# Kernel optimization log

Measured on AMD Instinct MI355X. Metric: run time of the kernel, lower is better.

Reference implementation:

```python
"""One inference step (DEPTH layers) of a hybrid decoder trunk serving a prompt group and a sample group with the same weights.

Trunk: even layers = parallel head groups of a multi-scale causal pooling mixer (A) and a chunked causal spatial-gating MLP (B) behind one combined input projection and one output projection; odd layers = short gated convolution mixer (C). Every mixer branch carries its own SiLU gate path (Mamba-style widening, no separate channel mixer). Every layer then cross-attends (4 heads) into 256 memory tokens. Pre-RMSNorm, plain residual adds, final RMSNorm. No positional encoding (all mixers are position-aware by construction).

Inputs:
  x_prompt    (BATCH, SEQ, D_MODEL)          prompt tokens, positions 0..SEQ-1
  x_sample    (DEC_BATCH, DEC_SEQ, D_MODEL)  new tokens at positions PAST_LEN..PAST_LEN+DEC_SEQ-1
  mem_prompt  (BATCH, N_MEM, D_MODEL)        memory tokens of the prompt group
  state_pool  (N_EVEN, DEC_BATCH, POOL_CTX, W_A)   last 15 pooling-input rows per even layer
  state_conv  (N_ODD, DEC_BATCH, CONV_CTX, W_C)    last 2 convolution-input rows per odd layer
  cache_mem_k (DEPTH, DEC_BATCH, N_MEM, XA_HEADS, XA_HD)  memory keys per layer
  cache_mem_v (DEPTH, DEC_BATCH, N_MEM, XA_HEADS, XA_HD)  memory values per layer
  followed by the weights.
N_EVEN = (DEPTH + 1) // 2, N_ODD = DEPTH // 2.

Output tuple:
  y_prompt          (BATCH, SEQ, D_MODEL)
  y_sample          (DEC_BATCH, DEC_SEQ, D_MODEL)
  new_pool_prompt   (N_EVEN, BATCH, POOL_CTX, W_A)
  new_pool_sample   (N_EVEN, DEC_BATCH, POOL_CTX, W_A)
  new_conv_prompt   (N_ODD, BATCH, CONV_CTX, W_C)
  new_conv_sample   (N_ODD, DEC_BATCH, CONV_CTX, W_C)
  new_sgu_v_sample  (N_EVEN, DEC_BATCH, DEC_SEQ, W_B)   normalised v rows opening the new 128-chunk
  new_mem_k_prompt  (DEPTH, BATCH, N_MEM, XA_HEADS, XA_HD)
  new_mem_v_prompt  (DEPTH, BATCH, N_MEM, XA_HEADS, XA_HD)
"""
import jax, jax.numpy as jnp
from jax import lax

D_MODEL = 1024
BATCH = 8
SEQ = 2048
DEPTH = 4
DEC_BATCH = 128
DEC_SEQ = 1
PAST_LEN = 16384

W_A = D_MODEL
W_B = D_MODEL
W_C = 2 * D_MODEL
POOL_WINDOWS = (2, 4, 8, 16)
POOL_GROUPS = 4
POOL_GW = W_A // POOL_GROUPS
POOL_CTX = 15
SGU_GROUPS = 4
SGU_GW = W_B // SGU_GROUPS
CHUNK = 128
CONV_WIDTH = 3
CONV_CTX = CONV_WIDTH - 1
N_MEM = 256
XA_HEADS = 4
XA_HD = D_MODEL // XA_HEADS
EPS = 1e-6


def rms_norm(x, g):
    xf = x.astype(jnp.float32)
    y = xf * lax.rsqrt(jnp.mean(xf * xf, axis=-1, keepdims=True) + EPS)
    return (y * g.astype(jnp.float32)).astype(x.dtype)


def causal_multi_pool(ext, n_new, pos0):
    """ext: (b, POOL_CTX + n_new, W_A), context rows then new rows.
    Returns trailing-window mean minus the token for the n_new rows, per channel group."""
    n_ctx = ext.shape[1] - n_new
    cs = jnp.cumsum(ext.astype(jnp.float32), axis=1)
    cs = jnp.pad(cs, ((0, 0), (1, 0), (0, 0)))
    pos = pos0 + jnp.arange(n_new)
    outs = []
    for g, w in enumerate(POOL_WINDOWS):
        sl = slice(g * POOL_GW, (g + 1) * POOL_GW)
        hi = cs[:, n_ctx + 1:n_ctx + 1 + n_new, sl]
        lo = cs[:, n_ctx + 1 - w:n_ctx + 1 - w + n_new, sl]
        cnt = jnp.minimum(pos + 1, w).astype(jnp.float32)[None, :, None]
        outs.append((hi - lo) / cnt)
    mean = jnp.concatenate(outs, axis=-1)
    return (mean - ext[:, n_ctx:].astype(jnp.float32)).astype(ext.dtype)


def chunk_spatial_mix(v, w_s, b_s):
    """v: (b, L, W_B); sequence starts on a chunk boundary. Causal per-chunk position mixing per head group."""
    b, L, _ = v.shape
    n_chunks = -(-L // CHUNK)
    lp = n_chunks * CHUNK
    vp = jnp.pad(v, ((0, 0), (0, lp - L), (0, 0))).reshape(b, n_chunks, CHUNK, SGU_GROUPS, SGU_GW)
    mask = jnp.tril(jnp.ones((CHUNK, CHUNK), dtype=bool))
    w = jnp.where(mask[None], w_s, jnp.zeros_like(w_s))
    mixed = jnp.einsum('gts,bnsgc->bntgc', w, vp) + b_s.T[None, None, :, :, None]
    return mixed.reshape(b, lp, W_B)[:, :L]


def pool_sgu_mixer(h, pool_buf, pos0, w_in, pool_maps, pool_scale, sgu_w, sgu_b, sgu_g, w_out):
    """h: (b, L, D). Returns mixer output, new pooling buffer, normalised v rows."""
    b, L, _ = h.shape
    z = h @ w_in
    xa = z[..., :W_A]
    ga = z[..., W_A:2 * W_A]
    u = z[..., 2 * W_A:2 * W_A + W_B]
    v = z[..., 2 * W_A + W_B:2 * W_A + 2 * W_B]
    gb = z[..., 2 * W_A + 2 * W_B:]
    ext = jnp.concatenate([pool_buf, xa], axis=1)
    pooled = causal_multi_pool(ext, L, pos0).reshape(b, L, POOL_GROUPS, POOL_GW)
    ya = jnp.einsum('blgc,gcd->blgd', pooled, pool_maps).reshape(b, L, W_A) * pool_scale
    ya = ya * jax.nn.silu(ga)
    vn = rms_norm(v, sgu_g)
    yb = u * chunk_spatial_mix(vn, sgu_w, sgu_b) * jax.nn.silu(gb)
    out = jnp.concatenate([ya, yb], axis=-1) @ w_out
    return out, ext[:, -POOL_CTX:], vn


def short_conv_mixer(h, conv_buf, w_in, conv_w, w_out):
    """h: (b, L, D). y = W_out(B * conv3(C * x) * silu(g))."""
    L = h.shape[1]
    z = h @ w_in
    bg = z[..., :W_C]
    cg = z[..., W_C:2 * W_C]
    xc = z[..., 2 * W_C:3 * W_C]
    g = z[..., 3 * W_C:]
    ext = jnp.concatenate([conv_buf, cg * xc], axis=1)
    y = conv_w[0] * ext[:, 0:L] + conv_w[1] * ext[:, 1:L + 1] + conv_w[2] * ext[:, 2:L + 2]
    out = (bg * y * jax.nn.silu(g)) @ w_out
    return out, ext[:, -CONV_CTX:]


def memory_kv(mem, g, w_k, w_v):
    b, m, _ = mem.shape
    mn = rms_norm(mem, g)
    k = (mn @ w_k).reshape(b, m, XA_HEADS, XA_HD)
    v = (mn @ w_v).reshape(b, m, XA_HEADS, XA_HD)
    return k, v


def cross_attend(h, k, v, w_q, w_o):
    b, L, _ = h.shape
    q = (h @ w_q).reshape(b, L, XA_HEADS, XA_HD)
    s = jnp.einsum('blhd,bmhd->bhlm', q, k).astype(jnp.float32) * (XA_HD ** -0.5)
    p = jax.nn.softmax(s, axis=-1).astype(v.dtype)
    o = jnp.einsum('bhlm,bmhd->blhd', p, v).reshape(b, L, D_MODEL)
    return o @ w_o


def setup_inputs(seed: int = 0) -> dict:
    key = jax.random.key(seed)
    ks = jax.random.split(key, 26)
    n_even = (DEPTH + 1) // 2
    n_odd = DEPTH // 2

    def nrm(k, shape, scale=1.0):
        return jax.random.normal(k, shape, jnp.float32) * scale

    return {
        "x_prompt": nrm(ks[0], (BATCH, SEQ, D_MODEL)),
        "x_sample": nrm(ks[1], (DEC_BATCH, DEC_SEQ, D_MODEL)),
        "mem_prompt": nrm(ks[2], (BATCH, N_MEM, D_MODEL)),
        "state_pool": nrm(ks[3], (n_even, DEC_BATCH, POOL_CTX, W_A)),
        "state_conv": nrm(ks[4], (n_odd, DEC_BATCH, CONV_CTX, W_C)),
        "cache_mem_k": nrm(ks[5], (DEPTH, DEC_BATCH, N_MEM, XA_HEADS, XA_HD)),
        "cache_mem_v": nrm(ks[6], (DEPTH, DEC_BATCH, N_MEM, XA_HEADS, XA_HD)),
        "norm_mix_g": 1.0 + nrm(ks[7], (DEPTH, D_MODEL), 0.05),
        "norm_xattn_g": 1.0 + nrm(ks[8], (DEPTH, D_MODEL), 0.05),
        "norm_mem_g": 1.0 + nrm(ks[9], (DEPTH, D_MODEL), 0.05),
        "w_in_ab": nrm(ks[10], (n_even, D_MODEL, 2 * W_A + 3 * W_B), D_MODEL ** -0.5),
        "pool_maps": nrm(ks[11], (n_even, POOL_GROUPS, POOL_GW, POOL_GW), POOL_GW ** -0.5),
        "pool_scale": 0.5 + nrm(ks[12], (n_even, W_A), 0.05),
        "sgu_w": nrm(ks[13], (n_even, SGU_GROUPS, CHUNK, CHUNK), CHUNK ** -0.5),
        "sgu_b": 1.0 + nrm(ks[14], (n_even, SGU_GROUPS, CHUNK), 0.1),
        "sgu_g": 1.0 + nrm(ks[15], (n_even, W_B), 0.05),
        "w_out_ab": nrm(ks[16], (n_even, W_A + W_B, D_MODEL), (W_A + W_B) ** -0.5),
        "w_in_c": nrm(ks[17], (n_odd, D_MODEL, 4 * W_C), D_MODEL ** -0.5),
        "conv_w": nrm(ks[18], (n_odd, CONV_WIDTH, W_C), CONV_WIDTH ** -0.5),
        "w_out_c": nrm(ks[19], (n_odd, W_C, D_MODEL), W_C ** -0.5),
        "w_q": nrm(ks[20], (DEPTH, D_MODEL, D_MODEL), D_MODEL ** -0.5),
        "w_k": nrm(ks[21], (DEPTH, D_MODEL, D_MODEL), D_MODEL ** -0.5),
        "w_v": nrm(ks[22], (DEPTH, D_MODEL, D_MODEL), D_MODEL ** -0.5),
        "w_o": nrm(ks[23], (DEPTH, D_MODEL, D_MODEL), D_MODEL ** -0.5),
        "norm_final_g": 1.0 + nrm(ks[24], (D_MODEL,), 0.05),
    }


def reference(x_prompt, x_sample, mem_prompt, state_pool, state_conv, cache_mem_k, cache_mem_v,
              norm_mix_g, norm_xattn_g, norm_mem_g, w_in_ab, pool_maps, pool_scale, sgu_w, sgu_b,
              sgu_g, w_out_ab, w_in_c, conv_w, w_out_c, w_q, w_k, w_v, w_o, norm_final_g):
    bp = x_prompt.shape[0]
    xp, xs = x_prompt, x_sample
    pool_p, pool_s, conv_p, conv_s, vrows_s, mem_k_p, mem_v_p = [], [], [], [], [], [], []
    for i in range(DEPTH):
        j = i // 2
        hp = rms_norm(xp, norm_mix_g[i])
        hs = rms_norm(xs, norm_mix_g[i])
        if i % 2 == 0:
            prm = (w_in_ab[j], pool_maps[j], pool_scale[j], sgu_w[j], sgu_b[j], sgu_g[j], w_out_ab[j])
            zero_buf = jnp.zeros((bp, POOL_CTX, W_A), xp.dtype)
            op, buf_p, _ = pool_sgu_mixer(hp, zero_buf, 0, *prm)
            os_, buf_s, v_s = pool_sgu_mixer(hs, state_pool[j], PAST_LEN, *prm)
            pool_p.append(buf_p)
            pool_s.append(buf_s)
            vrows_s.append(v_s)
        else:
            zero_buf = jnp.zeros((bp, CONV_CTX, W_C), xp.dtype)
            op, buf_p = short_conv_mixer(hp, zero_buf, w_in_c[j], conv_w[j], w_out_c[j])
            os_, buf_s = short_conv_mixer(hs, state_conv[j], w_in_c[j], conv_w[j], w_out_c[j])
            conv_p.append(buf_p)
            conv_s.append(buf_s)
        xp = xp + op
        xs = xs + os_
        kp, vp = memory_kv(mem_prompt, norm_mem_g[i], w_k[i], w_v[i])
        mem_k_p.append(kp)
        mem_v_p.append(vp)
        xp = xp + cross_attend(rms_norm(xp, norm_xattn_g[i]), kp, vp, w_q[i], w_o[i])
        xs = xs + cross_attend(rms_norm(xs, norm_xattn_g[i]), cache_mem_k[i], cache_mem_v[i], w_q[i], w_o[i])
    y_prompt = rms_norm(xp, norm_final_g)
    y_sample = rms_norm(xs, norm_final_g)
    return (y_prompt, y_sample, jnp.stack(pool_p), jnp.stack(pool_s), jnp.stack(conv_p), jnp.stack(conv_s),
            jnp.stack(vrows_s), jnp.stack(mem_k_p), jnp.stack(mem_v_p))
```

## Files before the change

kernel.hip:

```cpp
#include <hip/hip_runtime.h>
#include <cstdio>
#include <cstdint>
#ifndef REP_MASK
#define REP_MASK 0
#endif
__device__ __forceinline__ int hw_lane() { int l; asm volatile("v_mbcnt_lo_u32_b32 %0, -1, 0\n\tv_mbcnt_hi_u32_b32 %0, -1, %0" : "=v"(l)); return l; }
namespace pg8 {
#define PG8_LAS __attribute__((address_space(3)))
typedef unsigned short bf16_t;
typedef short bf16x8 __attribute__((ext_vector_type(8)));
typedef float f32x4 __attribute__((ext_vector_type(4)));
typedef unsigned u32x4 __attribute__((ext_vector_type(4)));
constexpr int BM = 256, BK = 64, HALF = 128, HTB = HALF * BK * 2  , STAGE_BYTES = 8 * HTB, NXCD = 8, WGM = 8;

__host__ __device__ __forceinline__ int lds_byte(int r, int c) { const int st = (r >> 4) * 2 + (c >> 5), rr = r & 15, cc = c & 31, ob = rr * 64 + cc * 2; return st * 1024 + (ob ^ (((ob >> 9) & 1) << 5)); }
__host__ __device__ __forceinline__ void stage_rc(int b, int& R, int& C) { const int st = b / 1024, sb = b % 1024, swz = sb ^ (((sb >> 9) & 1) << 5); R = (st >> 1) * 16 + swz / 64; C = (st & 1) * 32 + (swz % 64) / 2; }
__host__ __device__ __forceinline__ int perm32(int rho) { const int n = rho >> 4, i = rho & 15; return 8 * (i >> 2) + 4 * n + (i & 3); }

struct Unit { int pm, pn; };
struct Gemm { const bf16_t* A; const bf16_t* Bt; int M, N, K; };

struct StaticOrder {
    int nM, nN, nwg, G, c;
    __host__ __device__ __forceinline__ void init(int M, int N, int G_, int c_) { nM = M / BM; nN = N / BM; nwg = nM * nN; G = G_; c = c_; }
    __host__ __device__ __forceinline__ bool next(int i, Unit& u) const {
        const long L = (long)i * G + c; if (L >= nwg) return false;
        int wgid = (int)L; { const int q = nwg / NXCD, r = nwg % NXCD, xcd = wgid % NXCD, off = wgid / NXCD; wgid = (xcd < r ? xcd * (q + 1) : r * (q + 1) + (xcd - r) * q) + off; }
        const int nig = WGM * nN, gid = wgid / nig, fm = gid * WGM, gsz = (nM - fm) < WGM ? (nM - fm) : WGM;
        u.pm = fm + ((wgid % nig) % gsz); u.pn = (wgid % nig) / gsz; return true;
    }
    __device__ __forceinline__ void a_ready(const Unit&) const {}
    __device__ __forceinline__ void done(const Unit&) const {}
};

typedef float f32x2cv __attribute__((ext_vector_type(2))); typedef __bf16 bf16x2cv __attribute__((ext_vector_type(2)));
__device__ __forceinline__ unsigned cvt_pk_bf16(float lo, float hi) { const f32x2cv v = {lo, hi}; return __builtin_bit_cast(unsigned, __builtin_convertvector(v, bf16x2cv)); }
template <class Epi, class Sched, bool ALIGN_EPI = false, bool SP2 = false>
__device__ __forceinline__ void gemm_phase(PG8_LAS unsigned char* lds, const Gemm g, const Sched& S, const Epi& E, const int wave_id) {
    int tid_ = (wave_id << 6) | hw_lane(); asm volatile("" : "+v"(tid_));
    const int tid = tid_, wid = __builtin_amdgcn_readfirstlane(tid >> 6), lane = tid & 63, wr = wid >> 2, wc = wid & 3, fr = lane & 15, fq = lane >> 4;
    const int K = g.K, nt = K / BK;
    unsigned voffA[2], voffB[2];
#pragma unroll
    for (int i = 0; i < 2; ++i) { int R, C; stage_rc(tid * 16 + i * 8192, R, C); const int Rb = Epi::PERM ? ((R & ~31) + perm32(R & 31)) : R;
        voffA[i] = (unsigned)(R * K + C) * 2u; voffB[i] = (unsigned)(Rb * K + C) * 2u; }
    const size_t kstep = (size_t)(BK * 2);
    const size_t hstep = (size_t)HALF * K * 2;
    const size_t tstep = 2 * hstep;
    const unsigned ldsw = (unsigned)wid * 1024u;
    const int aoff = lds_byte(wr * 64 + fr, fq * 8), boff = lds_byte(wc * 32 + fr, fq * 8);
#define PG8_SA(b, h) (((b) * 2 + (h)) * HTB)
#define PG8_SB(b, h) ((4 + (b) * 2 + (h)) * HTB)
#define PG8_STAGE(bufoff, gbase, voff) do { _Pragma("unroll") for (int _i = 0; _i < 2; ++_i) \
        __builtin_amdgcn_global_load_lds((const unsigned*)((const char*)(gbase) + (voff)[_i]), (PG8_LAS unsigned*)(lds + (bufoff) + ldsw + _i * 8192), 16, 0, 0); } while (0)
#define PG8_LDA(dst, b, h) do { _Pragma("unroll") for (int m = 0; m < 4; ++m) _Pragma("unroll") for (int k = 0; k < 2; ++k) dst[m][k] = *(const PG8_LAS bf16x8*)(lds + PG8_SA(b, h) + aoff + m * 2048 + k * 1024); } while (0)
#define PG8_LDB(dst, b, h) do { _Pragma("unroll") for (int n = 0; n < 2; ++n) _Pragma("unroll") for (int k = 0; k < 2; ++k) dst[n][k] = *(const PG8_LAS bf16x8*)(lds + PG8_SB(b, h) + boff + n * 2048 + k * 1024); } while (0)
#define PG8_MMA(ai, bj, At, Bt) do { __builtin_amdgcn_s_setprio(1); _Pragma("unroll") for (int m = 0; m < 4; ++m) _Pragma("unroll") for (int n = 0; n < 2; ++n) _Pragma("unroll") for (int k = 0; k < 2; ++k) \
        acc[ai][bj][m][n] = __builtin_amdgcn_mfma_f32_16x16x32_bf16(Bt[n][k], At[m][k], acc[ai][bj][m][n], 0, 0, 0); __builtin_amdgcn_s_setprio(0); } while (0)
#define PG8_WAIT_V(n) asm volatile("s_waitcnt vmcnt(" #n ")" ::: "memory")
#define PG8_WAIT_L(n) asm volatile("s_waitcnt lgkmcnt(" #n ")" ::: "memory")
#define PG8_BAR __builtin_amdgcn_s_barrier()
#define PG8_SCHED __builtin_amdgcn_sched_barrier(0)
    Unit cur, nxt; int ui = 0;
    if (!S.next(0, cur)) return;
    f32x4 acc[2][2][4][2];
#pragma unroll
    for (int a = 0; a < 2; ++a)
#pragma unroll
        for (int b = 0; b < 2; ++b)
#pragma unroll
            for (int m = 0; m < 4; ++m)
#pragma unroll
                for (int n = 0; n < 2; ++n) acc[a][b][m][n] = (f32x4){0.f, 0.f, 0.f, 0.f};
    bf16x8 At[4][2], B0[2][2], B1[2][2];
    const char* cA = (const char*)g.A + (size_t)cur.pm * tstep; const char* cB = (const char*)g.Bt + (size_t)cur.pn * tstep;
    S.a_ready(cur);
    if constexpr (SP2) {
        PG8_STAGE(PG8_SB(0, 0), cB, voffB); PG8_STAGE(PG8_SB(0, 1), cB + hstep, voffB); PG8_STAGE(PG8_SA(0, 0), cA, voffA); PG8_STAGE(PG8_SA(0, 1), cA + hstep, voffA);
        if (wr == 1) PG8_BAR;
        PG8_WAIT_V(2); PG8_BAR;
        PG8_STAGE(PG8_SB(1, 0), cB + kstep, voffB); PG8_STAGE(PG8_SA(1, 0), cA + kstep, voffA); PG8_STAGE(PG8_SB(1, 1), cB + hstep + kstep, voffB);
        PG8_WAIT_V(6); PG8_BAR;
    } else {
        PG8_STAGE(PG8_SB(0, 0), cB, voffB); PG8_STAGE(PG8_SA(0, 0), cA, voffA); PG8_STAGE(PG8_SB(0, 1), cB + hstep, voffB); PG8_STAGE(PG8_SA(0, 1), cA + hstep, voffA);
        if (wr == 1) PG8_BAR;
        PG8_WAIT_V(4); PG8_BAR;
        PG8_STAGE(PG8_SB(1, 0), cB + kstep, voffB); PG8_STAGE(PG8_SA(1, 0), cA + kstep, voffA); PG8_STAGE(PG8_SB(1, 1), cB + hstep + kstep, voffB);
// ... 413 lines not shown
                const float rs = u.pm == pm0 ? rtab[ai * 128 + wr * 64 + m * 16 + fr] : rstd16(rsq + (size_t)row * 16);
#pragma unroll
                for (int bj = 0; bj < 2; ++bj) *(u32x4*)(Q + (size_t)row * D + u.pn * 256 + bj * 128 + cw) = pack8(acc[ai][bj][m][0] * rs, acc[ai][bj][m][1] * rs);
            }
    }
};
struct EpiMemKV {
    static constexpr bool PERM = true, AFTER_DRAIN = false, REP_EPI = false;
    const float* rstdm; float* outk; float* outv; bf16_t* kb; bf16_t* vb;
    __device__ __forceinline__ void operator()(const f32x4 (&acc)[2][2][4][2], const Unit& u, int wr, int wc, int fr_, int fq_) const {
        int fr = fr_, fq = fq_; asm volatile("" : "+v"(fr), "+v"(fq));
        const int layer = u.pn >> 3, isv = (u.pn >> 2) & 1, cw = (u.pn & 3) * 256 + wc * 32 + 8 * fq;
        float* of = (isv ? outv : outk) + (size_t)layer * MMEM * D; bf16_t* ob = (isv ? vb : kb) + (size_t)layer * MMEM * D;
#pragma unroll
        for (int ai = 0; ai < 2; ++ai)
#pragma unroll
            for (int m = 0; m < 4; ++m) {
                const int row = u.pm * 256 + ai * 128 + wr * 64 + m * 16 + fr;
                const float rs = rstdm[row];
#pragma unroll
                for (int bj = 0; bj < 2; ++bj) {
                    const size_t off = (size_t)row * D + bj * 128 + cw;
                    const f32x4 v0 = acc[ai][bj][m][0] * rs, v1 = acc[ai][bj][m][1] * rs;
                    *(f32x4*)(of + off) = v0; *(f32x4*)(of + off + 4) = v1;
                    *(u32x4*)(ob + off) = pack8(v0, v1);
                }
            }
    }
};

struct TrItem { const float* wp; int ldw; const float* gk; float sc; bf16_t* wt; int K; };
__device__ __forceinline__ void p0_tr_desc(const float* W, int ldw, int K, int Nd, const float* gk, float sc, bf16_t* WT, int perm, int r, int lane, TrItem& t) {
    const int nblk = Nd / 32, kb = r / nblk, nb = r % nblk, dstn0 = 32 * nb, dn = dstn0 + (lane & 31);
    const int srccol = perm == 0 ? dn : (perm == 1 ? src_even(dn) : src_odd(dn));
    t.wp = W + (size_t)(64 * kb + (lane >> 5)) * ldw + srccol; t.ldw = ldw; t.gk = gk ? gk + 64 * kb : nullptr; t.sc = sc; t.wt = WT + (size_t)dstn0 * K + 64 * kb; t.K = K;
}
__device__ __forceinline__ void p0_resolve(Frame& F, int it, int lane, TrItem& t) {
    constexpr int I_AB1 = 16 * (NAB / 32), I_C1 = 16 * (NC / 32), I_2 = 32 * 32, I_SQ = 16 * 32, I_PM = 4 * 8;
    int r = it;
    if (r < 2 * I_AB1) { const int jj = r / I_AB1; p0_tr_desc(FIN(10) + (size_t)jj * D * NAB, NAB, D, NAB, FIN(7) + 2 * jj * D, 1.f, ((bf16_t*)(F.ws + WS_AB1)) + (size_t)jj * NAB * D, 1, r % I_AB1, lane, t); return; } r -= 2 * I_AB1;
    if (r < 2 * I_C1) { const int jj = r / I_C1; p0_tr_desc(FIN(17) + (size_t)jj * D * NC, NC, D, NC, FIN(7) + (2 * jj + 1) * D, 1.f, ((bf16_t*)(F.ws + WS_C1)) + (size_t)jj * NC * D, 2, r % I_C1, lane, t); return; } r -= 2 * I_C1;
    if (r < 2 * I_2) { const int jj = r / I_2; p0_tr_desc(FIN(16) + (size_t)jj * 2048 * D, D, 2048, D, nullptr, 1.f, ((bf16_t*)(F.ws + WS_AB2)) + (size_t)jj * D * 2048, 0, r % I_2, lane, t); return; } r -= 2 * I_2;
    if (r < 2 * I_2) { const int jj = r / I_2; p0_tr_desc(FIN(19) + (size_t)jj * 2048 * D, D, 2048, D, nullptr, 1.f, ((bf16_t*)(F.ws + WS_C2)) + (size_t)jj * D * 2048, 0, r % I_2, lane, t); return; } r -= 2 * I_2;
    if (r < 4 * I_SQ) { const int l = r / I_SQ; p0_tr_desc(FIN(20) + (size_t)l * D * D, D, D, D, FIN(8) + l * D, QSCALE, ((bf16_t*)(F.ws + WS_WQ)) + (size_t)l * D * D, 0, r % I_SQ, lane, t); return; } r -= 4 * I_SQ;
    if (r < 4 * I_SQ) { const int l = r / I_SQ; p0_tr_desc(FIN(21) + (size_t)l * D * D, D, D, D, FIN(9) + l * D, 1.f, ((bf16_t*)(F.ws + WS_WKV)) + (size_t)(2 * l) * D * D, 0, r % I_SQ, lane, t); return; } r -= 4 * I_SQ;
    if (r < 4 * I_SQ) { const int l = r / I_SQ; p0_tr_desc(FIN(22) + (size_t)l * D * D, D, D, D, FIN(9) + l * D, 1.f, ((bf16_t*)(F.ws + WS_WKV)) + (size_t)(2 * l + 1) * D * D, 0, r % I_SQ, lane, t); return; } r -= 4 * I_SQ;
    if (r < 4 * I_SQ) { const int l = r / I_SQ; p0_tr_desc(FIN(23) + (size_t)l * D * D, D, D, D, nullptr, 1.f, ((bf16_t*)(F.ws + WS_WO)) + (size_t)l * D * D, 0, r % I_SQ, lane, t); return; } r -= 4 * I_SQ;
    { const int jg = r / I_PM; p0_tr_desc(FIN(11) + (size_t)jg * 65536, 256, 256, 256, nullptr, 1.f, ((bf16_t*)(F.ws + WS_PMT)) + (size_t)jg * 65536, 0, r % I_PM, lane, t); }
}
__device__ __forceinline__ void p0_tr_load(const TrItem& t, int lane, float (&v)[32], f32x4& g0, f32x4& g1) {
    const int c = lane & 7;
    g0 = (f32x4){t.sc, t.sc, t.sc, t.sc}; g1 = g0;
    if (t.gk) { g0 = *(const f32x4*)(t.gk + 8 * c) * t.sc; g1 = *(const f32x4*)(t.gk + 8 * c + 4) * t.sc; }
#pragma unroll
    for (int i = 0; i < 32; ++i) v[i] = t.wp[(size_t)(2 * i) * t.ldw];
}
__device__ __forceinline__ void p0_tr_finish(const TrItem& t, int lane, const float (&v)[32], f32x4 g0, f32x4 g1, LAS float* scr) {
#pragma unroll
    for (int i = 0; i < 32; ++i) scr[(2 * i + (lane >> 5)) * 33 + (lane & 31)] = v[i];
    LDS_WAIT(); asm volatile("" ::: "memory");
    const int c = lane & 7;
#pragma unroll
    for (int jj = 0; jj < 4; ++jj) {
        const int n = (lane >> 3) + 8 * jj; const LAS float* s = scr + (8 * c) * 33 + n;
        u32x4 o; o.x = cvt_pk_bf16(s[0 * 33] * g0[0], s[1 * 33] * g0[1]); o.y = cvt_pk_bf16(s[2 * 33] * g0[2], s[3 * 33] * g0[3]); o.z = cvt_pk_bf16(s[4 * 33] * g1[0], s[5 * 33] * g1[1]); o.w = cvt_pk_bf16(s[6 * 33] * g1[2], s[7 * 33] * g1[3]);
        *(u32x4*)(t.wt + (size_t)n * t.K + 8 * c) = o;
    }
    LDS_WAIT(); asm volatile("" ::: "memory");
}
__device__ __forceinline__ float p0_row_finish(const f32x4 (&v)[4], bf16_t* dst, float* copy, int lane) {
    float s = 0.f;
#pragma unroll
    for (int jj = 0; jj < 4; ++jj) s += dot4(v[jj], v[jj]);
    s = wave_sum(s, lane);
    u32x2* o8 = (u32x2*)dst + lane;
#pragma unroll
    for (int jj = 0; jj < 4; ++jj) o8[64 * jj] = pack4(v[jj]);
    if (copy) {
#pragma unroll
        for (int jj = 0; jj < 4; ++jj) ((f32x4*)copy + lane)[64 * jj] = v[jj];
    }
    return s;
}
__device__ __forceinline__ void p0_prologue(Frame& F0) {
    Frame F = launder(F0);
    LAS float* scr = (LAS float*)(F.lds + F.wave * 16384);
    const int gw = F.bx * NWAVES + F.wave, NGW = F.G * NWAVES, lane = F.lane;
    constexpr int I_AB1 = 16 * (NAB / 32), I_C1 = 16 * (NC / 32), I_2 = 32 * 32, I_SQ = 16 * 32, I_PM = 4 * 8;
    constexpr int NITEMS = 2 * I_AB1 + 2 * I_C1 + 4 * I_2 + 16 * I_SQ + 8 * I_PM;
    if (gw < NITEMS) {
        TrItem cur, nxt; float va[32], vb[32]; f32x4 ga0, ga1, gb0, gb1;
        p0_resolve(F, gw, lane, cur); p0_tr_load(cur, lane, va, ga0, ga1);
        for (int it = gw; it < NITEMS; it += 2 * NGW) {
            const bool h1 = it + NGW < NITEMS, h2 = it + 2 * NGW < NITEMS;
            if (h1) { p0_resolve(F, it + NGW, lane, nxt); p0_tr_load(nxt, lane, vb, gb0, gb1); }
            p0_tr_finish(cur, lane, va, ga0, ga1, scr);
            if (h2) { p0_resolve(F, it + 2 * NGW, lane, cur); p0_tr_load(cur, lane, va, ga0, ga1); }
            if (h1) p0_tr_finish(nxt, lane, vb, gb0, gb1, scr);
        }
    }
    for (int m0 = 2 * gw; m0 < MP + MS + MMEM; m0 += 2 * NGW) {
        f32x4 v[2][4];
#pragma unroll
        for (int r = 0; r < 2; ++r) {
            const int m = m0 + r;
            const float* src = m < MP ? FIN(0) + (size_t)m * D : (m < MP + MS ? FIN(1) + (size_t)(m - MP) * D : FIN(2) + (size_t)(m - MP - MS) * D);
#pragma unroll
            for (int jj = 0; jj < 4; ++jj) v[r][jj] = ((const f32x4*)src + lane)[64 * jj];
        }
#pragma unroll
        for (int r = 0; r < 2; ++r) {
            const int m = m0 + r;
            if (m < MP) {
                const float s = p0_row_finish(v[r], ((bf16_t*)(F.ws + WS_XB)) + (size_t)m * D, nullptr, lane);
                if (lane < 16) ((float*)(F.ws + WS_RSQ))[(size_t)m * 16 + lane] = lane == 0 ? s : 0.f;
            } else if (m < MP + MS) {
                const int b = m - MP;
                const float s = p0_row_finish(v[r], ((bf16_t*)(F.ws + WS_XB)) + (size_t)m * D, ((float*)(F.ws + WS_XS)) + (size_t)b * D, lane);
                if (lane < 32) ((float*)(F.ws + WS_SMALL))[b * 32 + lane] = lane == 0 ? s : 0.f;
            } else {
                const int t = m - MP - MS;
                const float s = p0_row_finish(v[r], ((bf16_t*)(F.ws + WS_MEMB)) + (size_t)t * D, nullptr, lane);
                if (lane == 0) ((float*)(F.ws + WS_SMALL + 65536))[t] = rsqrtf(s * (1.0f / D) + EPS);
            }
        }
    }
}

__device__ __forceinline__ bf16x8 tr_frag(LAS unsigned char* p0, LAS unsigned char* p1) {
    const s16x4 lo = __builtin_amdgcn_ds_read_tr16_b64_v4i16((LAS s16x4*)p0);
    const s16x4 hi = __builtin_amdgcn_ds_read_tr16_b64_v4i16((LAS s16x4*)p1);
    return (bf16x8){lo[0], lo[1], lo[2], lo[3], hi[0], hi[1], hi[2], hi[3]};
}
#define MFMA16(a, b, c) __builtin_amdgcn_mfma_f32_16x16x32_bf16((a), (b), (c), 0, 0, 0)

constexpr int SGU_AS = 0, SGU_VS = 34816, SGU_RV = 34816 + 67584;
__device__ __forceinline__ void sgu_chunk(Frame& F0, int j, int n) {
    Frame F = launder(F0);
    LAS unsigned char* lds = F.lds;
    const int tid = F.tid, lane = F.lane, w = F.wave, fr = lane & 15, fq = lane >> 4, row0 = n * 128;
    LAS float* rvs = (LAS float*)(lds + SGU_RV);
    if (tid < 128) rvs[tid] = rstd16(((float*)(F.ws + WS_VSQ)) + (size_t)(row0 + tid) * 16);
    const bf16_t* ZV = ((bf16_t*)(F.ws + WS_Z)) + (size_t)2 * MP * D + (size_t)row0 * D;
    const bf16_t* ZUG = ((bf16_t*)(F.ws + WS_Z)) + (size_t)3 * MP * D + (size_t)row0 * D;
    bf16_t* A2 = ((bf16_t*)(F.ws + WS_A2)) + (size_t)row0 * 2048 + 1024;
    const unsigned voff = (unsigned)(tid >> 5) * (D * 2) + (unsigned)(tid & 31) * 16u;
    const unsigned woff = (unsigned)(tid >> 4) * 512u + (unsigned)(tid & 15) * 32u;
    const int wt_t = tid >> 4, wt_s0 = (tid & 15) * 8;
    const unsigned aoff = (unsigned)(tid >> 5) * 4096u + (unsigned)(tid & 31) * 16u;
    u32x4 vt[8]; f32x4 wt[8];
#define SGU_LOAD(g_) do { const char* vb_ = (const char*)(ZV + (g_) * 256); const char* wb_ = (const char*)(FIN(13) + (size_t)(j * 4 + (g_)) * 16384); \
        _Pragma("unroll") for (int i_ = 0; i_ < 8; ++i_) vt[i_] = *(const u32x4*)(vb_ + (size_t)(16 * i_) * D * 2 + voff); \
        _Pragma("unroll") for (int i_ = 0; i_ < 4; ++i_) { wt[2 * i_] = *(const f32x4*)(wb_ + (size_t)(32 * i_) * 512 + woff); wt[2 * i_ + 1] = *(const f32x4*)(wb_ + (size_t)(32 * i_) * 512 + woff + 16); } } while (0)
    SGU_LOAD(0);
    LDS_BARRIER();
#pragma unroll 1
    for (int g = 0; g < 4; ++g) {
#pragma unroll
        for (int i = 0; i < 8; ++i) *(LAS u32x4*)(lds + SGU_VS + ((tid >> 5) + 16 * i) * 528 + (tid & 31) * 16) = vt[i];
#pragma unroll
        for (int i = 0; i < 4; ++i) {
            const int t = wt_t + 32 * i; float v[8];
#pragma unroll
            for (int e = 0; e < 4; ++e) { v[e] = (wt_s0 + e <= t) ? wt[2 * i][e] * rvs[wt_s0 + e] : 0.f; v[4 + e] = (wt_s0 + 4 + e <= t) ? wt[2 * i + 1][e] * rvs[wt_s0 + 4 + e] : 0.f; }
            u32x4 o; o.x = cvt_pk_bf16(v[0], v[1]); o.y = cvt_pk_bf16(v[2], v[3]); o.z = cvt_pk_bf16(v[4], v[5]); o.w = cvt_pk_bf16(v[6], v[7]);
            *(LAS u32x4*)(lds + SGU_AS + t * 272 + wt_s0 * 2) = o;
        }
        LDS_BARRIER();
        if (g < 3) SGU_LOAD(g + 1);
        const int cg = g * 256 + 32 * w + 4 * fq;
        const unsigned lo_in = (unsigned)fr * (D * 2) + (unsigned)(32 * w + 4 * fq) * 2u, lo_out = (unsigned)fr * 4096u + (unsigned)(32 * w + 4 * fq) * 2u;
        u32x2 ugr[2][8];
#pragma unroll
        for (int nt = 0; nt < 2; ++nt)
#pragma unroll
            for (int mt = 0; mt < 8; ++mt) ugr[nt][mt] = *(const u32x2*)((const char*)(ZUG + (size_t)(16 * mt) * D + g * 256 + 16 * nt) + lo_in);
        f32x4 acc[8][2];
#pragma unroll
        for (int mt = 0; mt < 8; ++mt) { acc[mt][0] = (f32x4){0.f, 0.f, 0.f, 0.f}; acc[mt][1] = (f32x4){0.f, 0.f, 0.f, 0.f}; }
#pragma unroll
        for (int ks = 0; ks < 4; ++ks) {
            bf16x8 Bf[2];
#pragma unroll
// ... 438 lines not shown
#pragma unroll
                    for (int i = 0; i < 16; ++i) { mx = fmaxf(mx, fmaxf(fmaxf(S[i][0], S[i][1]), fmaxf(S[i][2], S[i][3]))); }
                    mx = fmaxf(mx, shx(mx, 16, lane)); mx = fmaxf(mx, shx(mx, 32, lane));
                    float sum = 0.f;
#pragma unroll
                    for (int i = 0; i < 16; ++i) {
#pragma unroll
                        for (int e = 0; e < 4; ++e) { S[i][e] = __builtin_amdgcn_exp2f(S[i][e] - mx); sum += S[i][e]; }
                    }
                    sum += shx(sum, 16, lane); sum += shx(sum, 32, lane);
                    inv = 1.0f / sum;
#pragma unroll
                    for (int a = 0; a < 8; ++a) {
                        u32x4 pw; pw.x = cvt_pk_bf16(S[2 * a][0], S[2 * a][1]); pw.y = cvt_pk_bf16(S[2 * a][2], S[2 * a][3]); pw.z = cvt_pk_bf16(S[2 * a + 1][0], S[2 * a + 1][1]); pw.w = cvt_pk_bf16(S[2 * a + 1][2], S[2 * a + 1][3]);
                        Pf[a] = __builtin_bit_cast(bf16x8, pw);
                    }
                }
            } else {
#pragma unroll
                for (int al = 0; al < 2; ++al)
#pragma unroll
                    for (int dt = 0; dt < 16; ++dt) {
                        LAS unsigned char* p = slot + (32 * al + 4 * fq + (fr >> 2)) * 528 + (16 * dt + 4 * (fr & 3)) * 2;
                        const bf16x8 Vf = tr_frag(p, p + 16 * 528);
                        Oa[dt] = MFMA16(Vf, Pf[2 * (c - 4) + al], (c == 4 && al == 0) ? zero4 : Oa[dt]);
                    }
            }
            if (c < 7) ATT_LSTORE((c + 1) & 1);
            __syncthreads();
        }
#pragma unroll
        for (int dt = 0; dt < 16; ++dt) *(u32x2*)(((bf16_t*)(F.ws + WS_O)) + rowq * D + h * 256 + 16 * dt + 4 * fq) = pack4(Oa[dt] * inv);
#undef ATT_GLOAD
#undef ATT_LSTORE
    }
#undef FA_SLOAD
    *(LAS f32x4*)(red + w * 512 + 4 * lane) = a0; *(LAS f32x4*)(red + w * 512 + 256 + 4 * lane) = a1;
    __syncthreads();
    {
        float o = 0.f;
#pragma unroll
        for (int ww = 0; ww < 8; ++ww) o += red[ww * 512 + tid];
        ((bf16_t*)(F.ws + WS_SO))[(size_t)sb * D + hp * 512 + tid] = (bf16_t)(cvt_pk_bf16(o, 0.f) & 0xffffu);
    }
    __syncthreads();
}
__device__ __forceinline__ void final_norm(Frame& F0) {
    Frame F = launder(F0);
    const int gwx = F.rk * NWAVES + F.wave, NGX = F.rw * NWAVES, lane = F.lane;
    f32x4 g[4];
#pragma unroll
    for (int jj = 0; jj < 4; ++jj) g[jj] = ((const f32x4*)FIN(24) + lane)[64 * jj];
    for (int p = gwx; p < SEQ / 2 + 8; p += NGX) {
        const int m0 = p < SEQ / 2 ? F.xq * SEQ + 2 * p : MP + 16 * F.xq + 2 * (p - SEQ / 2);
        f32x4 v[2][4];
#pragma unroll
        for (int r = 0; r < 2; ++r) {
            const int m = m0 + r;
            if (m < MP) {
                const u32x2* src = (const u32x2*)(((bf16_t*)(F.ws + WS_XB)) + (size_t)m * D) + lane;
#pragma unroll
                for (int jj = 0; jj < 4; ++jj) v[r][jj] = unpack4(src[64 * jj]);
            } else {
                const f32x4* src = (const f32x4*)(((float*)(F.ws + WS_XS)) + (size_t)(m - MP) * D) + lane;
#pragma unroll
                for (int jj = 0; jj < 4; ++jj) v[r][jj] = src[64 * jj];
            }
        }
#pragma unroll
        for (int r = 0; r < 2; ++r) {
            const int m = m0 + r; float s = 0.f;
#pragma unroll
            for (int jj = 0; jj < 4; ++jj) s += dot4(v[r][jj], v[r][jj]);
            float* dst = m < MP ? F.out + O_Y + (size_t)m * D : F.out + O_YS + (size_t)(m - MP) * D;
            const float rs = rsqrtf(wave_sum(s, lane) * (1.0f / D) + EPS);
#pragma unroll
            for (int jj = 0; jj < 4; ++jj) ((f32x4*)dst + lane)[64 * jj] = v[r][jj] * rs * g[jj];
        }
    }
}

struct Args { const float* in[25]; float* out; unsigned char* ws; int ph_lo, ph_hi; };
#define REP(bit) for (int rep_ = 0; rep_ < 1 + ((REP_MASK >> (bit)) & 1); ++rep_)
#ifndef XCD_LOCAL
#define XCD_LOCAL 1
#endif
#ifndef XCD_VID
#define XCD_VID 0
#endif
#ifndef MK_SPLIT
#define MK_SPLIT 0
#endif
__global__ void __launch_bounds__(NWAVES * 64, 2) fwd(Args args) {
    extern __shared__ __attribute__((aligned(16))) unsigned char lds_raw[];
    Frame F0;
    F0.lds = (LAS unsigned char*)lds_raw;
    F0.tid = threadIdx.x; F0.lane = F0.tid & 63; F0.wave = __builtin_amdgcn_readfirstlane(F0.tid >> 6); F0.G = gridDim.x; F0.bx = blockIdx.x;
    F0.in = (in_tab_t)__builtin_amdgcn_kernarg_segment_ptr();     F0.out = args.out; F0.ws = args.ws;
    for (int u = F0.tid; u < (LDS_BYTES - LDSCTL_OFF) / 4; u += NWAVES * 64) ((LAS unsigned*)(F0.lds + LDSCTL_OFF))[u] = 0u;
    __syncthreads();
    XcdBarrier bar; bar.wave = F0.wave; bar.bar = (unsigned*)(args.ws + WS_CTL) + CW_BAR; bar.x = 0; bar.st = nullptr;
    if (!MK_SPLIT) bar = xcd_barrier_post((unsigned*)(args.ws + WS_CTL) + CW_BAR, (volatile LAS unsigned*)(F0.lds + MISC_OFF) + 8, F0.wave);
    unsigned* rankw = (unsigned*)(args.ws + WS_CTL) + CW_RANK;
    const unsigned my_xcc = xb_xcc_id();
    unsigned my_rank = 0u;
    if (F0.tid == 0) ((volatile LAS unsigned*)(F0.lds + MISC_OFF))[12] = __hip_atomic_fetch_add(rankw + 64 * my_xcc, 1u, __ATOMIC_RELAXED, __HIP_MEMORY_SCOPE_AGENT);
    __syncthreads();
    my_rank = __builtin_amdgcn_readfirstlane(((volatile LAS unsigned*)(F0.lds + MISC_OFF))[12]);
    F0.vid = F0.bx;
    int ph = 0;
    bool local_ok = false;
    const int lo = args.ph_lo, hi = args.ph_hi;
#define PH_BEGIN if (ph >= lo && ph < hi) { Frame F = launder(F0);
#define PH_END } { const bool both_ = (ph >= lo && ph + 1 < hi); ++ph; if (!MK_SPLIT && both_) { XcdBarrier b2_ = bar; unsigned long long bp_ = uni64((unsigned long long)bar.bar); unsigned bx_ = __builtin_amdgcn_readfirstlane(bar.x); int bw_ = __builtin_amdgcn_readfirstlane(bar.wave); asm volatile("" : "+s"(bp_), "+s"(bx_), "+s"(bw_)); b2_.bar = (unsigned*)(GAS unsigned*)bp_; b2_.x = bx_; b2_.wave = bw_; if (local_ok && ph > 2) xcd_barrier_local(b2_); else xcd_barrier(b2_); if ((REP_MASK >> 19) & 1) xcd_barrier(b2_); if (ph == 2) local_ok = XCD_LOCAL && lo == 0 && __builtin_amdgcn_readfirstlane(__hip_atomic_load(rankw + 64 * 20, __ATOMIC_RELAXED, __HIP_MEMORY_SCOPE_AGENT)) == 0u;     } }

    PH_BEGIN REP(0) { p0_prologue(F0); __syncthreads(); } PH_END
    if (!MK_SPLIT && lo == 0) {
        unsigned nx = 0u, xi = 0u; bool even = (F0.G % 8) == 0;
        for (unsigned jx = 0; jx < 16; ++jx) { const unsigned c_ = __hip_atomic_load(rankw + 64 * jx, __ATOMIC_RELAXED, __HIP_MEMORY_SCOPE_AGENT); if (c_) { if (c_ != (unsigned)F0.G / 8u) even = false; if (jx < my_xcc) ++xi; ++nx; } }
        if (XCD_VID && even && nx == 8u) F0.vid = (int)(my_rank * 8u + xi);
        if (!(even && nx == 8u && (unsigned)(F0.bx % 8) == xi) && F0.tid == 0) __hip_atomic_store(rankw + 64 * 20, 1u, __ATOMIC_RELAXED, __HIP_MEMORY_SCOPE_AGENT);
        if (((REP_MASK >> 18) & 1) && !(even && nx == 8u && (unsigned)(F0.bx % 8) == xi) && F0.tid == 0) F0.out[O_YS + F0.bx] = __builtin_nanf("");
        F0.vid = __builtin_amdgcn_readfirstlane(F0.vid);
    }
    PH_BEGIN {
        if ((REP_MASK >> 17) & 1) {
            f32x4 pa[8]; bf16x8 pb = (bf16x8){(short)F.tid, 1, 2, 3, 4, 5, 6, 7};
#pragma unroll
            for (int i = 0; i < 8; ++i) pa[i] = (f32x4){(float)F.tid, 1.f, 2.f, (float)i};
#pragma unroll 1
            for (int it = 0; it < 512; ++it) {
#pragma unroll
                for (int r = 0; r < 4; ++r)
#pragma unroll
                    for (int i = 0; i < 8; ++i) pa[i] = MFMA16(pb, pb, pa[i]);
            }
            float sacc = 0.f;
#pragma unroll
            for (int i = 0; i < 8; ++i) sacc += pa[i][0] + pa[i][3];
            if (sacc == 12345.678f) ((float*)(F.ws + WS_Z))[F.tid] = sacc;
        }
        if ((REP_MASK >> 15) & 3) { pg8::Gemm gp{((bf16_t*)(F.ws + WS_XB)), ((bf16_t*)(F.ws + WS_C1)), MP, NC, ((REP_MASK >> 15) & 1) ? 1024 : 512}; pg8::StaticOrder Sp; Sp.init(MP, NC, F.G, (int)F.vid); EpiProbe Ep{((bf16_t*)(F.ws + WS_Z)), NC}; pg8::gemm_phase<EpiProbe, pg8::StaticOrder, true, true>(F.lds, gp, Sp, Ep, F.wave); }
        pg8::Gemm g{((bf16_t*)(F.ws + WS_MEMB)), ((bf16_t*)(F.ws + WS_WKV)), MMEM, 8192, D}; pg8::StaticOrder S; S.init(MMEM, 8192, F.G, (int)F.vid);
        EpiMemKV E{((float*)(F.ws + WS_SMALL + 65536)), F.out + O_MEMK, F.out + O_MEMV, ((bf16_t*)(F.ws + WS_KB)), ((bf16_t*)(F.ws + WS_VB))};
        REP(1) pg8::gemm_phase<EpiMemKV, pg8::StaticOrder, true, true>(F.lds, g, S, E, F.wave);
    } PH_END
#pragma unroll 1
    for (int l = 0; l < DEPTH; ++l) {
        const int j = l >> 1;
        if ((l & 1) == 0) {
            PH_BEGIN {
                pg8::Gemm g{((bf16_t*)(F.ws + WS_XB)), ((bf16_t*)(F.ws + WS_AB1)) + (size_t)j * NAB * D, MP, NAB, D}; pg8::StaticOrder S; S.init(MP, NAB, F.G, (int)F.vid);
                Unit u0{0, 0}; S.next(0, u0); rstd_table(((float*)(F.ws + WS_RSQ)), u0.pm, (LAS float*)(F.lds + RSTD_OFF), F.tid);
                EpiG1Even E{((float*)(F.ws + WS_RSQ)), ((bf16_t*)(F.ws + WS_Z)), ((float*)(F.ws + WS_VSQ)), F.out + O_POOLP + (size_t)j * 8 * 15 * 1024, (LAS const float*)(F.lds + RSTD_OFF), u0.pm};
                SEpiZ SE{((float*)(F.ws + WS_SMALL)), ((float*)(F.ws + WS_SZ)), 8192, 0};
                const bool s_first = (F.rk & 1) != 0;
                if (s_first) { REP(3) sgemm16<SEpiZ, NAB>(F, ((bf16_t*)(F.ws + WS_XB)) + (size_t)MP * D, ((bf16_t*)(F.ws + WS_AB1)) + (size_t)j * NAB * D, D, SE); }
                REP(2) pg8::gemm_phase<EpiG1Even, pg8::StaticOrder, true, true>(F.lds, g, S, E, F.wave);
                if (!s_first) { REP(3) sgemm16<SEpiZ, NAB>(F, ((bf16_t*)(F.ws + WS_XB)) + (size_t)MP * D, ((bf16_t*)(F.ws + WS_AB1)) + (size_t)j * NAB * D, D, SE); }
            } PH_END
            PH_BEGIN {
                REP(4) for (int i = F.rk; i < 32; i += F.rw) { if ((i & 1) == 0) sgu_chunk(F, j, 16 * F.xq + (i >> 1)); else pool_chunk(F, j, 16 * F.xq + (i >> 1)); }
                REP(5) for (int i = F.rk; i < 16; i += F.rw) sample_mix_even(F, j, 16 * F.xq + i);
            } PH_END
        } else {
            PH_BEGIN {
                pg8::Gemm g{((bf16_t*)(F.ws + WS_XB)), ((bf16_t*)(F.ws + WS_C1)) + (size_t)j * NC * D, MP, NC, D}; pg8::StaticOrder S; S.init(MP, NC, F.G, (int)F.vid);
                Unit u0{0, 0}; S.next(0, u0);
                for (int i = F.tid; i < 8 * 3 * 64; i += NWAVES * 64) { const int ui = i / 192, q = (i / 64) % 3, c = i & 63, pn = u0.pn + 4 * ui; ((LAS float*)(F.lds + CWL_OFF))[i] = pn < NC / 256 ? (FIN(18) + (size_t)j * 3 * 2048)[q * 2048 + pn * 64 + c] : 0.f; }
                rstd_table(((float*)(F.ws + WS_RSQ)), u0.pm, (LAS float*)(F.lds + RSTD_OFF), F.tid);
                EpiG1Odd E{((float*)(F.ws + WS_RSQ)), ((bf16_t*)(F.ws + WS_A2)), FIN(18) + (size_t)j * 3 * 2048, F.out + O_CONVP + (size_t)j * 8 * 2 * 2048, ((float*)(F.ws + WS_SIDE)), (LAS float*)(F.lds + HALO_OFF), (LAS const float*)(F.lds + RSTD_OFF), u0.pm, (LAS const float*)(F.lds + CWL_OFF), u0.pn};
                SEpiZ SE{((float*)(F.ws + WS_SMALL)), ((float*)(F.ws + WS_SZ)), 8192, 1};
                const bool s_first = (F.rk & 1) != 0;
                if (s_first) { REP(3) sgemm16<SEpiZ, NC>(F, ((bf16_t*)(F.ws + WS_XB)) + (size_t)MP * D, ((bf16_t*)(F.ws + WS_C1)) + (size_t)j * NC * D, D, SE); }
                REP(6) pg8::gemm_phase<EpiG1Odd, pg8::StaticOrder, true, true>(F.lds, g, S, E, F.wave);
                if (!s_first) { REP(3) sgemm16<SEpiZ, NC>(F, ((bf16_t*)(F.ws + WS_XB)) + (size_t)MP * D, ((bf16_t*)(F.ws + WS_C1)) + (size_t)j * NC * D, D, SE); }
            } PH_END
            PH_BEGIN {
                REP(5) for (int i = F.rk; i < 16; i += F.rw) sample_conv_odd(F, j, 16 * F.xq + i);
            } PH_END
        }
        PH_BEGIN {
            const bf16_t* W2 = ((l & 1) ? ((bf16_t*)(F.ws + WS_C2)) : ((bf16_t*)(F.ws + WS_AB2))) + (size_t)j * D * 2048;
            pg8::Gemm g{((bf16_t*)(F.ws + WS_A2)), W2, MP, D, 2048}; pg8::StaticOrder S; S.init(MP, D, F.G, (int)F.vid);
            if (l & 1) { Unit fu; for (int i = 0; S.next(i, fu); ++i) conv_fixup(((float*)(F.ws + WS_SIDE)), FIN(18) + (size_t)j * 3 * 2048, ((bf16_t*)(F.ws + WS_A2)), fu.pm, F.tid); asm volatile("s_waitcnt vmcnt(0)" ::: "memory"); __syncthreads(); }
            EpiRes E{((bf16_t*)(F.ws + WS_XB)), ((float*)(F.ws + WS_RSQ))};
            pg8::gemm_phase<EpiRes, pg8::StaticOrder, true, true>(F.lds, g, S, E, F.wave);
            SEpiRes SE{((float*)(F.ws + WS_XS)), ((bf16_t*)(F.ws + WS_XB)) + (size_t)MP * D, ((float*)(F.ws + WS_SMALL))};
            sgemm16<SEpiRes, D>(F, ((bf16_t*)(F.ws + WS_SA2)), W2, 2048, SE);
        } PH_END
        PH_BEGIN {
            pg8::Gemm g{((bf16_t*)(F.ws + WS_XB)), ((bf16_t*)(F.ws + WS_WQ)) + (size_t)l * D * D, MP, D, D}; pg8::StaticOrder S; S.init(MP, D, F.G, (int)F.vid);
            Unit u0{0, 0}; S.next(0, u0); rstd_table(((float*)(F.ws + WS_RSQ)), u0.pm, (LAS float*)(F.lds + RSTD_OFF), F.tid);
            EpiQ E{((float*)(F.ws + WS_RSQ)), ((bf16_t*)(F.ws + WS_Q)), (LAS const float*)(F.lds + RSTD_OFF), u0.pm};
            REP(8) pg8::gemm_phase<EpiQ, pg8::StaticOrder, true, true>(F.lds, g, S, E, F.wave);
            SEpiQ SE{((float*)(F.ws + WS_SMALL)), ((float*)(F.ws + WS_SQ))};
            REP(9) sgemm16<SEpiQ, D>(F, ((bf16_t*)(F.ws + WS_XB)) + (size_t)MP * D, ((bf16_t*)(F.ws + WS_WQ)) + (size_t)l * D * D, D, SE);
        } PH_END
        PH_BEGIN {
            if (F.G == 256) { REP(10) attn_fused(F, l); }
            else { attn_prompt(F, l); attn_sample(F, l); }
        } PH_END
        PH_BEGIN {
            pg8::Gemm g{((bf16_t*)(F.ws + WS_O)), ((bf16_t*)(F.ws + WS_WO)) + (size_t)l * D * D, MP, D, D}; pg8::StaticOrder S; S.init(MP, D, F.G, (int)F.vid);
            EpiRes E{((bf16_t*)(F.ws + WS_XB)), ((float*)(F.ws + WS_RSQ))};
            pg8::gemm_phase<EpiRes, pg8::StaticOrder, true, true>(F.lds, g, S, E, F.wave);
            SEpiRes SE{((float*)(F.ws + WS_XS)), ((bf16_t*)(F.ws + WS_XB)) + (size_t)MP * D, ((float*)(F.ws + WS_SMALL))};
            sgemm16<SEpiRes, D>(F, ((bf16_t*)(F.ws + WS_SO)), ((bf16_t*)(F.ws + WS_WO)) + (size_t)l * D * D, D, SE);
        } PH_END
    }
    PH_BEGIN final_norm(F0); PH_END
#undef PH_BEGIN
#undef PH_END
}
constexpr int N_PHASES = 2 + 6 * DEPTH + 1;

extern "C" void kernel_launch(void* const* d_in, const int* in_sizes, int n_in, void* d_out, int out_size, void* d_ws, size_t ws_size, hipStream_t stream) {
    static int grid = 0;
    if (grid == 0) {
        if (n_in != 25 || in_sizes[0] != MP * D || (size_t)out_size != O_END || ws_size < WS_END) { fprintf(stderr, "kernel_launch: unexpected shapes (n_in %d, in0 %d, out %d, ws %zu); nothing launched\n", n_in, n_in > 0 ? in_sizes[0] : -1, out_size, ws_size); grid = -1; return; }
        int dev = 0, cus = 0, per_cu = 0;
        if (hipGetDevice(&dev) != hipSuccess || hipDeviceGetAttribute(&cus, hipDeviceAttributeMultiprocessorCount, dev) != hipSuccess) { fprintf(stderr, "kernel_launch: device query failed\n"); grid = -1; return; }
        if (hipFuncSetAttribute((const void*)fwd, hipFuncAttributeMaxDynamicSharedMemorySize, LDS_BYTES) != hipSuccess) { fprintf(stderr, "kernel_launch: hipFuncSetAttribute failed\n"); grid = -1; return; }
        if (hipOccupancyMaxActiveBlocksPerMultiprocessor(&per_cu, (const void*)fwd, NWAVES * 64, LDS_BYTES) != hipSuccess || per_cu < 1) fprintf(stderr, "kernel_launch: note: occupancy query reports %d workgroups per CU\n", per_cu);
        (void)hipGetLastError();
        grid = cus;
    }
    if (grid < 0) return;
    if (hipMemsetAsync((char*)d_ws + WS_CTL, 0, CTL_ZERO_BYTES, stream) != hipSuccess) { fprintf(stderr, "kernel_launch: memset failed\n"); return; }
    Args a{};
    for (int i = 0; i < 25; ++i) a.in[i] = (const float*)d_in[i];
    a.out = (float*)d_out; a.ws = (unsigned char*)d_ws;
// ... 10 lines not shown
```

Before: 2.024 ms.

## Split weight-transpose prologue, defer layer-1+ weights to odd blocks before layer loop

The prologue weight conversion/transpose work is partitioned into two sets: items needed by the first layer (part A) run in the prologue on all blocks, while items only needed later (second half of layer-0 weights, odd-layer conv weights, etc.) are processed by odd-indexed blocks after the memory-KV phase. A global counter with release/acquire fences is waited on before layer 1 so the deferred weights are ready. This shortens the critical path before the first layer at the cost of extra synchronisation and uneven per-block load.

```diff
diff --git a/kernel.hip b/kernel.hip
--- a/kernel.hip
+++ b/kernel.hip
@@ -3,6 +3,18 @@
 #include <cstdint>
 #ifndef REP_MASK
 #define REP_MASK 0
+#endif
+#ifndef SPLIT_PROLOGUE
+#define SPLIT_PROLOGUE 1
+#endif
+#ifndef XCD_LOCAL
+#define XCD_LOCAL 1
+#endif
+#ifndef XCD_VID
+#define XCD_VID 0
+#endif
+#ifndef MK_SPLIT
+#define MK_SPLIT 0
 #endif
 __device__ __forceinline__ int hw_lane() { int l; asm volatile("v_mbcnt_lo_u32_b32 %0, -1, 0\n\tv_mbcnt_hi_u32_b32 %0, -1, %0" : "=v"(l)); return l; }
 namespace pg8 {
@@ -582,23 +594,51 @@
     }
     return s;
 }
+namespace p0seg {
+constexpr int I_AB1 = 16 * (NAB / 32), I_C1 = 16 * (NC / 32), I_2 = 32 * 32, I_SQ = 16 * 32, I_PM = 4 * 8;
+constexpr int O_AB1 = 0, O_C1 = 2 * I_AB1, O_AB2 = O_C1 + 2 * I_C1, O_C2 = O_AB2 + 2 * I_2, O_Q = O_C2 + 2 * I_2, O_K = O_Q + 4 * I_SQ, O_V = O_K + 4 * I_SQ, O_O = O_V + 4 * I_SQ, O_P = O_O + 4 * I_SQ, NITEMS = O_P + 8 * I_PM;
+constexpr int NA = I_AB1 + I_2 + I_SQ + 8 * I_SQ + I_SQ + 4 * I_PM, NB = NITEMS - NA;
+__device__ __forceinline__ int item_a(int i) {
+    if (i < I_AB1) return O_AB1 + i; i -= I_AB1;
+    if (i < I_2) return O_AB2 + i; i -= I_2;
+    if (i < I_SQ) return O_Q + i; i -= I_SQ;
+    if (i < 8 * I_SQ) return O_K + i; i -= 8 * I_SQ;
+    if (i < I_SQ) return O_O + i; i -= I_SQ;
+    return O_P + i;
+}
+__device__ __forceinline__ int item_b(int i) {
+    if (i < I_AB1) return O_AB1 + I_AB1 + i; i -= I_AB1;
+    if (i < 2 * I_C1) return O_C1 + i; i -= 2 * I_C1;
+    if (i < I_2) return O_AB2 + I_2 + i; i -= I_2;
+    if (i < 2 * I_2) return O_C2 + i; i -= 2 * I_2;
+    if (i < 3 * I_SQ) return O_Q + I_SQ + i; i -= 3 * I_SQ;
+    if (i < 3 * I_SQ) return O_O + I_SQ + i; i -= 3 * I_SQ;
+    return O_P + 4 * I_PM + i;
+}
+}
+__device__ __forceinline__ void p0_weights(Frame& F0, int part, int gw, int NGW) {
+    Frame F = launder(F0);
+    LAS float* scr = (LAS float*)(F.lds + F.wave * 16384);
+    const int lane = F.lane;
+    const int n = part == 0 ? p0seg::NA : (part == 1 ? p0seg::NB : p0seg::NITEMS);
+#define P0_ITEM(i_) (part == 0 ? p0seg::item_a(i_) : (part == 1 ? p0seg::item_b(i_) : (i_)))
+    if (gw < n) {
+        TrItem cur, nxt; float va[32], vb[32]; f32x4 ga0, ga1, gb0, gb1;
+        p0_resolve(F, P0_ITEM(gw), lane, cur); p0_tr_load(cur, lane, va, ga0, ga1);
+        for (int it = gw; it < n; it += 2 * NGW) {
+            const bool h1 = it + NGW < n, h2 = it + 2 * NGW < n;
+            if (h1) { p0_resolve(F, P0_ITEM(it + NGW), lane, nxt); p0_tr_load(nxt, lane, vb, gb0, gb1); }
+            p0_tr_finish(cur, lane, va, ga0, ga1, scr);
+            if (h2) { p0_resolve(F, P0_ITEM(it + 2 * NGW), lane, cur); p0_tr_load(cur, lane, va, ga0, ga1); }
+            if (h1) p0_tr_finish(nxt, lane, vb, gb0, gb1, scr);
+        }
+    }
+#undef P0_ITEM
+}
 __device__ __forceinline__ void p0_prologue(Frame& F0) {
     Frame F = launder(F0);
-    LAS float* scr = (LAS float*)(F.lds + F.wave * 16384);
     const int gw = F.bx * NWAVES + F.wave, NGW = F.G * NWAVES, lane = F.lane;
-    constexpr int I_AB1 = 16 * (NAB / 32), I_C1 = 16 * (NC / 32), I_2 = 32 * 32, I_SQ = 16 * 32, I_PM = 4 * 8;
-    constexpr int NITEMS = 2 * I_AB1 + 2 * I_C1 + 4 * I_2 + 16 * I_SQ + 8 * I_PM;
-    if (gw < NITEMS) {
-        TrItem cur, nxt; float va[32], vb[32]; f32x4 ga0, ga1, gb0, gb1;
-        p0_resolve(F, gw, lane, cur); p0_tr_load(cur, lane, va, ga0, ga1);
-        for (int it = gw; it < NITEMS; it += 2 * NGW) {
-            const bool h1 = it + NGW < NITEMS, h2 = it + 2 * NGW < NITEMS;
-            if (h1) { p0_resolve(F, it + NGW, lane, nxt); p0_tr_load(nxt, lane, vb, gb0, gb1); }
-            p0_tr_finish(cur, lane, va, ga0, ga1, scr);
-            if (h2) { p0_resolve(F, it + 2 * NGW, lane, cur); p0_tr_load(cur, lane, va, ga0, ga1); }
-            if (h1) p0_tr_finish(nxt, lane, vb, gb0, gb1, scr);
-        }
-    }
+    p0_weights(F0, (!MK_SPLIT && SPLIT_PROLOGUE) ? 0 : 2, gw, NGW);
     for (int m0 = 2 * gw; m0 < MP + MS + MMEM; m0 += 2 * NGW) {
         f32x4 v[2][4];
 #pragma unroll
@@ -1203,15 +1243,6 @@
 
 struct Args { const float* in[25]; float* out; unsigned char* ws; int ph_lo, ph_hi; };
 #define REP(bit) for (int rep_ = 0; rep_ < 1 + ((REP_MASK >> (bit)) & 1); ++rep_)
-#ifndef XCD_LOCAL
-#define XCD_LOCAL 1
-#endif
-#ifndef XCD_VID
-#define XCD_VID 0
-#endif
-#ifndef MK_SPLIT
-#define MK_SPLIT 0
-#endif
 __global__ void __launch_bounds__(NWAVES * 64, 2) fwd(Args args) {
     extern __shared__ __attribute__((aligned(16))) unsigned char lds_raw[];
     Frame F0;
@@ -1266,9 +1297,23 @@
         EpiMemKV E{((float*)(F.ws + WS_SMALL + 65536)), F.out + O_MEMK, F.out + O_MEMV, ((bf16_t*)(F.ws + WS_KB)), ((bf16_t*)(F.ws + WS_VB))};
         REP(1) pg8::gemm_phase<EpiMemKV, pg8::StaticOrder, true, true>(F.lds, g, S, E, F.wave);
     } PH_END
+    unsigned* pbw = (unsigned*)(args.ws + WS_CTL) + CW_RANK + 64 * 24;
+    if (!MK_SPLIT && SPLIT_PROLOGUE && lo == 0 && (F0.bx & 1)) {
+        p0_weights(F0, 1, (F0.bx >> 1) * NWAVES + F0.wave, ((F0.G + 1) >> 1) * NWAVES);
+        asm volatile("s_waitcnt vmcnt(0)" ::: "memory"); __syncthreads();
+        if (F0.wave == 0 && hw_lane() == 0) { __builtin_amdgcn_fence(__ATOMIC_RELEASE, "agent"); asm volatile("s_waitcnt vmcnt(0)" ::: "memory"); (void)__hip_atomic_fetch_add(pbw, 1u, __ATOMIC_RELAXED, __HIP_MEMORY_SCOPE_AGENT); }
+    }
 #pragma unroll 1
     for (int l = 0; l < DEPTH; ++l) {
         const int j = l >> 1;
+        if (!MK_SPLIT && SPLIT_PROLOGUE && lo == 0 && l == 1) {
+            if (F0.wave == 0 && hw_lane() == 0) {
+                const unsigned want = (unsigned)F0.G >> 1; unsigned sp = 0u;
+                while (__hip_atomic_load(pbw, __ATOMIC_RELAXED, __HIP_MEMORY_SCOPE_AGENT) < want) { __builtin_amdgcn_s_sleep(2); if (++sp > (1u << 22)) { atomicAdd((unsigned*)(args.ws + WS_CTL) + CW_BAR + XB_TMO, 1u); break; } }
+                __builtin_amdgcn_fence(__ATOMIC_ACQUIRE, "agent"); asm volatile("s_waitcnt vmcnt(0)" ::: "memory");
+            }
+            __syncthreads();
+        }
         if ((l & 1) == 0) {
             PH_BEGIN {
                 pg8::Gemm g{((bf16_t*)(F.ws + WS_XB)), ((bf16_t*)(F.ws + WS_AB1)) + (size_t)j * NAB * D, MP, NAB, D}; pg8::StaticOrder S; S.init(MP, NAB, F.G, (int)F.vid);
```

Result: faster. 1.974 ms (-2.5%).
